# Optimization experiments

Measured on AMD Instinct MI355X. Metric: run time of the kernel, lower is better.

## Reference

```python
import math
import jax
import jax.numpy as jnp
from jax import lax

D_MODEL = 2048
BATCH = 16
SEQ = 256
DEPTH = 4
DEC_BATCH = 2
DEC_SEQ = 4096
PAST_LEN = 256

GRID_W = 64
N_MOD = 9
D_FF = 5632
N_EVEN = (DEPTH + 1) // 2
N_ODD = DEPTH // 2
D_RWKV = D_MODEL // 2
RWKV_HEAD = 64
H_RWKV = D_RWKV // RWKV_HEAD
W_LORA = 64
A_LORA = 64
G_LORA = 160
RWKV_PROJ = 3 * D_RWKV + W_LORA + A_LORA + G_LORA
RWKV_SPLITS = [D_RWKV, 2 * D_RWKV, 3 * D_RWKV, 3 * D_RWKV + W_LORA, 3 * D_RWKV + W_LORA + A_LORA]
RWKV_GN_EPS = 64e-5
H_MLA = D_MODEL // 256
QK_NOPE = 128
QK_ROPE = 64
V_HEAD = 128
Q_RANK = D_MODEL // 4
KV_RANK = D_MODEL // 8
MLA_PROJ = Q_RANK + KV_RANK + QK_ROPE
IN_EVEN = RWKV_PROJ + MLA_PROJ
MIX_EVEN = D_RWKV + H_MLA * V_HEAD
ROPE_THETA = 10000.0
Q_BLOCK = 128
D_HYENA = D_MODEL
HYENA_ORDER = 2
POS_EMB = 33
FILT_HIDDEN = 64
HYENA_TARGET = 1e-2
FAST_DECAY_PCT = 0.3
SLOW_DECAY_PCT = 1.5


def rmsnorm(x, g, eps=1e-6):
    xf = x.astype(jnp.float32)
    y = xf * lax.rsqrt(jnp.mean(xf * xf, axis=-1, keepdims=True) + eps)
    return y.astype(x.dtype) * g


def modulate(h, shift, scale):
    return h * (1.0 + scale) + shift


def shift_prev(x):
    return jnp.pad(x[:, :-1], ((0, 0), (1, 0), (0, 0)))


def shift_next(x):
    return jnp.pad(x[:, 1:], ((0, 0), (0, 1), (0, 0)))


def swiglu(h, w_in, w_out):
    gate, up = jnp.split(h @ w_in, 2, axis=-1)
    return (jax.nn.silu(gate) * up) @ w_out


def grid_angles(L):
    rows = L // GRID_W
    row = jnp.repeat(jnp.arange(rows, dtype=jnp.float32), GRID_W)
    col = jnp.tile(jnp.arange(GRID_W, dtype=jnp.float32), rows)
    half = QK_ROPE // 2
    inv = 1.0 / (ROPE_THETA ** (jnp.arange(0, half, 2, dtype=jnp.float32) / half))
    return row[:, None] * inv[None, :], col[:, None] * inv[None, :]


def rope_half(x, ang):
    c = jnp.cos(ang)[None, :, None, :].astype(x.dtype)
    s = jnp.sin(ang)[None, :, None, :].astype(x.dtype)
    x1, x2 = jnp.split(x, 2, axis=-1)
    return jnp.concatenate([x1 * c - x2 * s, x2 * c + x1 * s], axis=-1)


def axial_rope(x):
    ang_r, ang_c = grid_angles(x.shape[1])
    xr, xc = jnp.split(x, 2, axis=-1)
    return jnp.concatenate([rope_half(xr, ang_r), rope_half(xc, ang_c)], axis=-1)


def attend(q, k, v, scale):
    B, Tq, H, dq = q.shape
    blk = min(Q_BLOCK, Tq)
    nb = Tq // blk
    qb = jnp.moveaxis(q.reshape(B, nb, blk, H, dq), 1, 0)

    def one_block(q_blk):
        s = jnp.einsum('bqhd,bkhd->bhqk', q_blk, k, preferred_element_type=jnp.float32) * scale
        p = jax.nn.softmax(s, axis=-1)
        return jnp.einsum('bhqk,bkhd->bqhd', p.astype(v.dtype), v)

    o = lax.map(one_block, qb)
    return jnp.moveaxis(o, 0, 1).reshape(B, Tq, H, v.shape[-1])


def rwkv_scan(S0, r, w, k, v, kk, a, reverse):
    seq = tuple(jnp.swapaxes(t, 0, 1) for t in (r, w, k, v, kk, a))

    def step(S, inp):
        r_t, w_t, k_t, v_t, kk_t, a_t = inp
        sa = jnp.einsum('bhvk,bhk->bhv', S, -kk_t)
        S = (S * w_t[:, :, None, :] + sa[..., None] * (kk_t * a_t)[:, :, None, :]
             + v_t[..., None] * k_t[:, :, None, :])
        return S, jnp.einsum('bhvk,bhk->bhv', S, r_t)

    S_fin, y = lax.scan(step, S0.astype(jnp.float32), seq, reverse=reverse)
    return jnp.swapaxes(y, 0, 1), S_fin


def rwkv_branch(z, p, S0):
    B, T, _ = z.shape
    f32 = jnp.float32
    z = z + p['mu_prev'] * (shift_prev(z) - z) + p['mu_next'] * (shift_next(z) - z)
    r, k, v, xw, xa, xg = jnp.split(z, RWKV_SPLITS, axis=-1)
    heads = lambda t: t.reshape(B, T, H_RWKV, RWKV_HEAD).astype(f32)
    kk = heads(k * p['k_k'])
    kk = kk / jnp.maximum(jnp.sqrt(jnp.sum(kk * kk, axis=-1, keepdims=True)), 1e-12)
    g = jax.nn.sigmoid(xg) @ p['g2']
    tw = jnp.tanh(xw)
    rh, vh = heads(r), heads(v)
    y_dirs, s_dirs, bonus = [], [], 0.0
    for d in range(2):
        wl = -jax.nn.softplus(-(p['w0'][d] + tw @ p['w2'][d]).astype(f32)) - 0.5
        decay = jnp.exp(-jnp.exp(wl))
        a = jax.nn.sigmoid(p['a0'][d] + xa @ p['a2'][d])
        kd = heads(k * (1.0 + (a - 1.0) * p['k_a']))
        y_d, s_d = rwkv_scan(S0[:, d], rh, heads(decay), kd, vh, kk, heads(a), reverse=(d == 1))
        y_dirs.append(y_d)
        s_dirs.append(s_d)
        bonus = bonus + jnp.sum(rh * kd * p['r_k'].astype(f32), axis=-1, keepdims=True) * vh
    y = y_dirs[0] + y_dirs[1]
    mu = jnp.mean(y, axis=-1, keepdims=True)
    var = jnp.mean(jnp.square(y - mu), axis=-1, keepdims=True)
    y = ((y - mu) * lax.rsqrt(var + RWKV_GN_EPS)).reshape(B, T, D_RWKV)
    y = y * p['gn_w'] + p['gn_b'] + bonus.reshape(B, T, D_RWKV)
    return y.astype(z.dtype) * g, jnp.stack(s_dirs, axis=1)


def mla_branch(z, p, ckv_ctx, kr_ctx):
    B, T, _ = z.shape
    cq, ckv, kr = jnp.split(z, [Q_RANK, Q_RANK + KV_RANK], axis=-1)
    cq = rmsnorm(cq, p['q_norm'])
    ckv = rmsnorm(ckv, p['kv_norm'])
    q = (cq @ p['w_qb']).reshape(B, T, H_MLA, QK_NOPE + QK_ROPE)
    q_nope, q_rope = jnp.split(q, [QK_NOPE], axis=-1)
    kr_h = kr[:, :, None, :]
    if ckv_ctx is None:
        keys_ckv, keys_kr = ckv, kr_h
    else:
        q_rope = axial_rope(q_rope)
        keys_ckv = jnp.concatenate([ckv, ckv_ctx], axis=1)
        keys_kr = jnp.concatenate([axial_rope(kr_h), kr_ctx[:, :, None, :]], axis=1)
    Tk = keys_ckv.shape[1]
    kv = (keys_ckv @ p['w_kvb']).reshape(B, Tk, H_MLA, QK_NOPE + V_HEAD)
    k_nope, v = jnp.split(kv, [QK_NOPE], axis=-1)
    k = jnp.concatenate([k_nope, jnp.broadcast_to(keys_kr, (B, Tk, H_MLA, QK_ROPE))], axis=-1)
    o = attend(jnp.concatenate([q_nope, q_rope], axis=-1), k, v, (QK_NOPE + QK_ROPE) ** -0.5)
    return o.reshape(B, T, H_MLA * V_HEAD), ckv, kr


def even_mixer(h, p, ctx):
    z = h @ p['w_in']
    z_rwkv, z_mla = jnp.split(z, [RWKV_PROJ], axis=-1)
    if ctx is None:
        S0 = jnp.zeros((h.shape[0], 2, H_RWKV, RWKV_HEAD, RWKV_HEAD), jnp.float32)
        y_r, S = rwkv_branch(z_rwkv, p, S0)
        y_m, ckv, kr = mla_branch(z_mla, p, None, None)
        state = (S, ckv, kr)
    else:
        ckv_ctx, kr_ctx, S0 = ctx
        y_r, _ = rwkv_branch(z_rwkv, p, S0)
        y_m, _, _ = mla_branch(z_mla, p, ckv_ctx, kr_ctx)
        state = None
    return jnp.concatenate([y_r, y_m], axis=-1) @ p['w_out'], state


def hyena_filters(L, p):
    f32 = jnp.float32
    t = jnp.arange(L, dtype=f32)
    t_norm = t / max(L - 1, 1)
    bands = (POS_EMB - 1) // 2
    freqs = jnp.linspace(1e-4, bands - 1, bands, dtype=f32)
    ang = (2.0 * math.pi / L) * t[:, None] * freqs[None, :]
    z = jnp.concatenate([t_norm[:, None], jnp.cos(ang), -jnp.sin(ang)], axis=-1).astype(p['filt_w1'].dtype)
    h = jnp.sin(p['filt_freq'][0] * (z @ p['filt_w1'] + p['filt_b1']))
    h = jnp.sin(p['filt_freq'][1] * (h @ p['filt_w2'] + p['filt_b2']))
    h = (h @ p['filt_w3']).astype(f32).reshape(L, HYENA_ORDER, 2, D_HYENA)
    deltas = jnp.linspace(abs(math.log(HYENA_TARGET)) / SLOW_DECAY_PCT,
                          abs(math.log(HYENA_TARGET)) / FAST_DECAY_PCT, D_HYENA, dtype=f32)
    h = h * jnp.exp(-t_norm[:, None] * deltas[None, :])[:, None, None, :]
    kern = jnp.concatenate([h[:, :, 0], jnp.zeros((1, HYENA_ORDER, D_HYENA), f32), h[1:, :, 1][::-1]], axis=0)
    kern = kern / jnp.sum(jnp.abs(kern), axis=0, keepdims=True)
    return jnp.fft.rfft(kern, axis=0)


def fftconv(u, K, bias):
    T = u.shape[1]
    uf = u.astype(jnp.float32)
    U = jnp.fft.rfft(uf, n=2 * T, axis=1)
    y = jnp.fft.irfft(U * K[None], n=2 * T, axis=1)[:, :T]
    return (y + uf * bias.astype(jnp.float32)).astype(u.dtype)


def hyena_mixer(h, p):
    z = h @ p['w_in']
    cw = p['conv_w']
    z = cw[0] * shift_prev(z) + cw[1] * z + cw[2] * shift_next(z) + p['conv_b']
    x1, x2, v = jnp.split(z, 3, axis=-1)
    K = hyena_filters(h.shape[1], p)
    y = v
    for n, gate in enumerate((x1, x2)):
        y = gate * fftconv(y, K[:, n], p['bias'][n])
    return y @ p['w_out'], None


def trunk_layer(x, mod, norm_g, ffn_in, ffn_out, mixer):
    sh1, sc1, g1, sh2, sc2, g2, sh3, sc3, g3 = jnp.split(mod, N_MOD, axis=-1)
    x = x + 0.5 * g1 * swiglu(modulate(rmsnorm(x, norm_g[0]), sh1, sc1), ffn_in[0], ffn_out[0])
    y, state = mixer(modulate(rmsnorm(x, norm_g[1]), sh2, sc2))
    x = x + g2 * y
    x = x + 0.5 * g3 * swiglu(modulate(rmsnorm(x, norm_g[2]), sh3, sc3), ffn_in[1], ffn_out[1])
    return x, state


def setup_inputs(seed: int = 0) -> dict:
    key = jax.random.key(seed)
    ks = iter(jax.random.split(key, 64))
    f32 = jnp.float32

    def nrm(shape, scale):
        return jax.random.normal(next(ks), shape, f32) * scale

    def unif(shape, lo, hi):
        return jax.random.uniform(next(ks), shape, f32, lo, hi)

    D = D_MODEL
    return {
        'x_prompt': nrm((BATCH, SEQ, D), 1.0),
        'x_sample': nrm((DEC_BATCH, DEC_SEQ, D), 1.0),
# ... rest of the reference not shown
```

## Files before the change

kernel.hip:

```cpp
#include <hip/hip_runtime.h>
#include <cstdio>
#include <cstdint>
#include <utility>
#define DI __device__ __forceinline__
#define GAS __attribute__((address_space(1)))
#define LAS __attribute__((address_space(3)))
#define CAS __attribute__((address_space(4)))
typedef unsigned short bf16;
typedef unsigned v4u __attribute__((ext_vector_type(4)));
typedef unsigned v2u __attribute__((ext_vector_type(2)));
typedef float f32x4v __attribute__((ext_vector_type(4)));
typedef float f32x2v __attribute__((ext_vector_type(2)));
typedef float f32x16v __attribute__((ext_vector_type(16)));
typedef short s16x8v __attribute__((ext_vector_type(8)));
typedef short s16x4v __attribute__((ext_vector_type(4)));

constexpr int D = 2048, MP = 4096, MS = 8192, MT = 12288, MKV = 12800;
constexpr int DFF = 5632, NFF1 = 11264;
constexpr int ZE_N = 4192, ZE_P = 4352;
constexpr int SCAN_P = 9 * 1024;
constexpr int NCH = 32, CHL = 4096 / NCH;
constexpr int MODL = 3 * 18432;

DI int lane_id_v() { int l; asm volatile("v_mbcnt_lo_u32_b32 %0, -1, 0\n\tv_mbcnt_hi_u32_b32 %0, -1, %0" : "=v"(l)); return l; }
// ... 440 lines not shown
constexpr size_t WS_H = WS_X + 96 * MiB;
constexpr size_t WS_ACT = WS_H + 48 * MiB;
constexpr size_t WS_Z = WS_ACT + 132 * MiB;
constexpr size_t WS_SCAN = WS_Z + 288 * MiB;
constexpr size_t SCAN_BYTES = 432 * MiB;
constexpr size_t WS_KBUF = WS_SCAN + 2 * SCAN_BYTES;
constexpr size_t WS_LA = WS_KBUF + 48 * MiB;
constexpr size_t WS_GB = WS_LA + 10 * MiB;
constexpr size_t WS_CQ = WS_GB + 48 * MiB;
constexpr size_t WS_CKV = WS_CQ + 12 * MiB;
constexpr size_t WS_KR = WS_CKV + 8 * MiB;
constexpr size_t WS_Q = WS_KR + 2 * MiB;
constexpr size_t WS_KN = WS_Q + 36 * MiB;
constexpr size_t WS_VT = WS_KN + 26 * MiB;
constexpr size_t WS_YSC = WS_VT + 26 * MiB;
constexpr size_t WS_PQ = WS_ACT;
constexpr size_t WS_SST = WS_ACT + 64 * MiB;
constexpr size_t WS_PST = WS_ACT + 96 * MiB;
constexpr size_t WS_MIX = WS_YSC + 96 * MiB;
constexpr size_t WS_KSS = WS_MIX + 48 * MiB;
constexpr size_t WS_KSP = WS_KSS + 258 * MiB;
constexpr size_t WS_END = WS_KSP + 18 * MiB;
static_assert((size_t)NCH * 64 * 2 * 16384 <= 64 * MiB && (size_t)NCH * 64 * 16384 <= 32 * MiB, "PQ / SST inside the ACT region");
constexpr size_t ZT_S_OFF = (size_t)16 * 6144 * 256 * 4;
constexpr size_t VT_S_OFF = (size_t)16 * 1024 * 256 * 2;

constexpr size_t OUT_YS = (size_t)MP * D, OUT_CKV = (size_t)MT * D, OUT_KR = OUT_CKV + 16 * 2 * 256 * 256, OUT_ST = OUT_KR + 16 * 2 * 256 * 64, OUT_END = OUT_ST + (size_t)16 * 2 * 2 * 16 * 64 * 64;

constexpr int LDS_RING = 131072, LDS_BYTES = 147456, LDS_CTL = LDS_BYTES - 512;

struct KArgs { const float* in[42]; float* out; unsigned char* ws; int ph_lo, ph_hi; };
enum { I_XP = 0, I_XS, I_CCKV, I_CKR, I_ST, I_C, I_CCTX, I_WMOD, I_BMOD, I_NG, I_WFI, I_WFO, I_FNG, I_WINE, I_MUP, I_MUN, I_W0, I_W2, I_A0, I_A2, I_G2, I_KK, I_KA, I_RK, I_GNW, I_GNB,
       I_QN, I_KVN, I_WQB, I_WKVB, I_WOE, I_WINO, I_CW, I_CB, I_FW1, I_FB1, I_FW2, I_FB2, I_FW3, I_FFR, I_HB, I_WOO };

struct Ctx {
    LAS unsigned char* lds; unsigned char* ws; const float* const* in; float* out;
    int tid, lane, wave, G, gw, NGW, vb, bx, zs;
};

DI void tr_item(const float* W, int ldw, int K, bf16* WT, int dstrow0, int srccol0, int k0, LAS float* scr, int lane) {
    float v[32];
#pragma unroll
    for (int i = 0; i < 32; ++i) v[i] = W[(size_t)(k0 + 2 * i + (lane >> 5)) * ldw + srccol0 + (lane & 31)];
#pragma unroll
    for (int i = 0; i < 32; ++i) scr[(2 * i + (lane >> 5)) * 33 + (lane & 31)] = v[i];
    asm volatile("s_waitcnt lgkmcnt(0)" ::: "memory");
    const int c = lane & 7;
#pragma unroll
    for (int j = 0; j < 4; ++j) { const int n = (lane >> 3) + 8 * j; const LAS float* s = scr + (8 * c) * 33 + n;
        v4u o; o.x = pk2(s[0 * 33], s[1 * 33]); o.y = pk2(s[2 * 33], s[3 * 33]); o.z = pk2(s[4 * 33], s[5 * 33]); o.w = pk2(s[6 * 33], s[7 * 33]);
        *(v4u*)(WT + (size_t)(dstrow0 + n) * K + k0 + 8 * c) = o; }
    asm volatile("s_waitcnt lgkmcnt(0)" ::: "memory");
}
template <int MODE> DI void tr_matrix(Ctx& C, const float* W, int ldw, int K, bf16* WT, int ndst, int nsrc, int gw, int NGW, int it0 = 0, int it1 = 0x7fffffff) {
    LAS float* scr = (LAS float*)(C.lds + C.wave * 8704);
    const int nkb = K / 64, nnb = ndst / 32, nit = nkb * nnb;
    for (int it = it0 + gw; it < (nit < it1 ? nit : it1); it += NGW) {
        const int kb = it / nnb, nb = it % nnb, dr = nb * 32;
        int sc = dr;
        if (MODE == 1) { const int p = dr >> 8, sg = (dr >> 7) & 1, j = dr & 127; sc = sg * 5632 + 128 * p + j; }
        if (MODE == 2 && dr >= nsrc) {
            const int c = C.lane & 7;
#pragma unroll
            for (int j = 0; j < 4; ++j) { const int n = (C.lane >> 3) + 8 * j; *(v4u*)(WT + (size_t)(dr + n) * K + kb * 64 + 8 * c) = (v4u){0u, 0u, 0u, 0u}; }
            continue;
        }
        tr_item(W, ldw, K, WT, dr, sc, kb * 64, scr, C.lane);
    }
}
template <class Fn> DI void cvt_small(Ctx& C, bf16* dst, int N, int K, Fn f) {
    const int total = N * (K / 8);
    for (int idx = C.bx * 512 + C.tid; idx < total; idx += C.G * 512) {
        const int n = idx % N, k8 = idx / N; float v[8];
#pragma unroll
        for (int i = 0; i < 8; ++i) v[i] = f(n, k8 * 8 + i);
        v4u o; o.x = pk2(v[0], v[1]); o.y = pk2(v[2], v[3]); o.z = pk2(v[4], v[5]); o.w = pk2(v[6], v[7]);
        *(v4u*)(dst + (size_t)n * K + k8 * 8) = o;
    }
}

DI void phase_prologue(Ctx& C) {
    const float* const* in = C.in; unsigned char* ws = C.ws;
    tr_matrix<1>(C, in[I_WFI], NFF1, 2048, (bf16*)(ws + WS_W1T), NFF1, NFF1, C.gw, C.NGW);
    tr_matrix<0>(C, in[I_WFO], 2048, DFF, (bf16*)(ws + WS_W2T), 2048, 2048, C.gw, C.NGW);
    for (int i = 0; i < 2; ++i) tr_matrix<2>(C, in[I_WINE] + (size_t)i * 2048 * ZE_N, ZE_N, 2048, (bf16*)(ws + WS_WINE) + (size_t)i * ZE_P * 2048, ZE_P, ZE_N, C.gw, C.NGW);
    for (int i = 0; i < 2; ++i) tr_matrix<0>(C, in[I_WOE] + (size_t)i * 2048 * 2048, 2048, 2048, (bf16*)(ws + WS_WOUTE) + (size_t)i * 2048 * 2048, 2048, 2048, C.gw, C.NGW);
    for (int i = 0; i < 2; ++i) tr_matrix<0>(C, in[I_WINO] + (size_t)i * 2048 * 6144, 6144, 2048, (bf16*)(ws + WS_WINO) + (size_t)i * 6144 * 2048, 6144, 6144, C.gw, C.NGW);
    for (int i = 0; i < 2; ++i) tr_matrix<0>(C, in[I_WOO] + (size_t)i * 2048 * 2048, 2048, 2048, (bf16*)(ws + WS_WOUTO) + (size_t)i * 2048 * 2048, 2048, 2048, C.gw, C.NGW);
    for (int e = 0; e < 2; ++e) {
        const float* wqb = in[I_WQB] + (size_t)e * 512 * 1536;
        cvt_small(C, (bf16*)(ws + WS_WQ) + (size_t)e * 1536 * 512, 1536, 512, [=](int n, int k) { const int hd = n / 192, wi = n % 192; int sc;
            if (wi < 128) sc = wi; else { const int idx = wi - 128, hf = idx >> 5, r = idx & 31; sc = 128 + 32 * hf + 16 * (r & 1) + (r >> 1); }
            return wqb[(size_t)k * 1536 + hd * 192 + sc]; });
        const float* wkv = in[I_WKVB] + (size_t)e * 256 * 2048;
        cvt_small(C, (bf16*)(ws + WS_WKN) + (size_t)e * 1024 * 256, 1024, 256, [=](int n, int k) { return wkv[(size_t)k * 2048 + (n >> 7) * 256 + (n & 127)]; });
        cvt_small(C, (bf16*)(ws + WS_WV) + (size_t)e * 1024 * 256, 1024, 256, [=](int n, int k) { return wkv[(size_t)k * 2048 + (n >> 7) * 256 + 128 + (n & 127)]; });
        const float* w2 = in[I_W2] + (size_t)e * 2 * 64 * 1024; const float* a2 = in[I_A2] + (size_t)e * 2 * 64 * 1024; const float* g2 = in[I_G2] + (size_t)e * 160 * 1024;
        cvt_small(C, (bf16*)(ws + WS_WLORA) + (size_t)e * 5120 * 384, 5120, 384, [=](int n, int k) { const int seg = n >> 10, c = n & 1023; float v = 0.f;
            if (seg < 2) { if (k < 64) v = w2[((size_t)seg * 64 + k) * 1024 + c]; }
            else if (seg < 4) { if (k >= 64 && k < 128) v = a2[((size_t)(seg - 2) * 64 + (k - 64)) * 1024 + c]; }
            else { if (k >= 128 && k < 288) v = g2[(size_t)(k - 128) * 1024 + c]; }
            return v; });
    }
    { const float* w3 = in[I_FW3];
      cvt_small(C, (bf16*)(ws + WS_W3T), 16384, 256, [=](int n, int k) { const int o = n >> 13, col = n & 8191; float v = 0.f; if ((k >> 6) == o) v = w3[((size_t)o * 64 + (k & 63)) * 8192 + col]; return v; }); }
    { LAS float* sl = (LAS float*)(C.lds + 8 * 8704);
      for (int it = C.bx; it < 4 * 8 * 9; it += C.G) {
          const int l = it / 72, kc = (it / 9) % 8, cc = it % 9;
          __syncthreads();
          for (int i = C.tid; i < 768; i += 512) { const int j = i >> 8, k = kc * 256 + (i & 255); const float cv = j == 0 ? in[I_CCTX][k] : in[I_C][(j - 1) * 2048 + k]; sl[i] = silu_f(cv); }
// ... 120 lines not shown
            const float rot = e2 == 0 ? kr * cs.x - xo * cs.y : kr * cs.x + xo * cs.y;
            KR[(size_t)row * 64 + lane] = (bf16)f2bf(shfl_idx(rot, rope_src(lane))); }
    }
}

template <int N> DI float fmac_bc(float acc, float op, float s) { asm("v_fmac_f32_dpp %0, %1, %2 row_newbcast:%3 row_mask:0xf bank_mask:0xf" : "+v"(acc) : "v"(op), "v"(s), "n"(N)); return acc; }
template <int N> DI float mul_bc(float op, float s) { float r; asm("v_mul_f32_dpp %0, %1, %2 row_newbcast:%3 row_mask:0xf bank_mask:0xf" : "=v"(r) : "v"(op), "v"(s), "n"(N)); return r; }
struct ScanOps { f32x4v kk, w, kka, kd, r; float vv; };
typedef __attribute__((__vector_size__(4 * sizeof(int)))) int rsrc_t;
DI f32x4v bl128(__amdgpu_buffer_rsrc_t r, unsigned vo, unsigned so) { return __builtin_bit_cast(f32x4v, __builtin_amdgcn_raw_buffer_load_b128(r, (int)vo, (int)so, 0)); }
DI float bl32(__amdgpu_buffer_rsrc_t r, unsigned vo, unsigned so) { return __builtin_bit_cast(float, __builtin_amdgcn_raw_buffer_load_b32(r, (int)vo, (int)so, 0)); }
template <int MODE> DI ScanOps scan_load(__amdgpu_buffer_rsrc_t rs, unsigned so, unsigned lo, unsigned lv, int d) {
    ScanOps o;
    o.kk = bl128(rs, lo + 2u * 4096u, so); o.w = bl128(rs, lo + (3u + (unsigned)d) * 4096u, so); o.kka = bl128(rs, lo + (5u + (unsigned)d) * 4096u, so);
    if (MODE != 0) { o.kd = bl128(rs, lo + (7u + (unsigned)d) * 4096u, so); o.vv = bl32(rs, lv + 4096u, so); } else { o.kd = (f32x4v){0.f, 0.f, 0.f, 0.f}; o.vv = 0.f; }
    if (MODE == 2) o.r = bl128(rs, lo, so); else o.r = (f32x4v){0.f, 0.f, 0.f, 0.f};
    return o;
}
template <int MODE, int J> DI void scan_col_a(const ScanOps& o, const float (&S)[64], float (&sa)[4]) { sa[J & 3] = fmac_bc<(J >> 2)>(sa[J & 3], o.kk[J & 3], S[J]); }
template <int MODE, int J> DI void scan_col_b(const ScanOps& o, float (&S)[64], float sa, float (&y)[4]) {
    float t = mul_bc<(J >> 2)>(o.w[J & 3], S[J]);
    t = fmac_bc<(J >> 2)>(t, o.kka[J & 3], sa);
    if (MODE != 0) t = fmac_bc<(J >> 2)>(t, o.kd[J & 3], o.vv);
    S[J] = t;
    if (MODE == 2) y[J & 3] = fmac_bc<(J >> 2)>(y[J & 3], o.r[J & 3], t);
}
template <int MODE, int... Js> DI float scan_step(const ScanOps& o, float (&S)[64], std::integer_sequence<int, Js...>) {
    float sa[4] = {0.f, 0.f, 0.f, 0.f}, y[4] = {0.f, 0.f, 0.f, 0.f};
    (scan_col_a<MODE, Js>(o, S, sa), ...);
    const float sat = -((sa[0] + sa[1]) + (sa[2] + sa[3]));
    (scan_col_b<MODE, Js>(o, S, sat, y), ...);
    return (y[0] + y[1]) + (y[2] + y[3]);
}
template <int MODE> DI void scan_wave(const float* SCp, int row0, int rstep, int nsteps, int h, int d, float (&S)[64], float* yout, int lane) {
    const __amdgpu_buffer_rsrc_t rs = __builtin_amdgcn_make_buffer_rsrc((void*)SCp, 0, (int)((size_t)MT * SCAN_P * 4), 0x00020000);
    const __amdgpu_buffer_rsrc_t ry = __builtin_amdgcn_make_buffer_rsrc((void*)yout, 0, (int)((size_t)MT * 1024 * 4), 0x00020000);
    const int so0 = (row0 * SCAN_P + h * 64) * 4, sstep = rstep * SCAN_P * 4, last = nsteps - 1;
    int yo = (row0 * 1024 + h * 64) * 4; const int ystep = rstep * 4096;
    const unsigned lo = 16u * (unsigned)(lane & 15), lv = 4u * (unsigned)lane;
#define SC_LD(s_) scan_load<MODE>(rs, (unsigned)(so0 + ((s_) < last ? (s_) : last) * sstep), lo, lv, d)
#define SC_ST(o_) do { const float y_ = scan_step<MODE>(o_, S, std::make_integer_sequence<int, 64>{}); if (MODE == 2) __builtin_amdgcn_raw_buffer_store_b32(__builtin_bit_cast(unsigned, y_), ry, (int)lv, yo, 0); yo += ystep; } while (0)
    ScanOps o0 = SC_LD(0), o1 = SC_LD(1), o2 = SC_LD(2), o3;
    for (int s = 0; s < nsteps; s += 4) {
        o3 = SC_LD(s + 3); SC_ST(o0);
        o0 = SC_LD(s + 4); SC_ST(o1);
        o1 = SC_LD(s + 5); SC_ST(o2);
        o2 = SC_LD(s + 6); SC_ST(o3);
    }
#undef SC_LD
#undef SC_ST
}
DI void phase_scan1(Ctx& C, int e, int qslot) {
    const float* SCp = (const float*)(C.ws + WS_SCAN + (size_t)e * SCAN_BYTES); float* PQ = (float*)(C.ws + WS_PQ); float* Y = (float*)(C.ws + WS_YSC);
    const int nit = 512 + 64 * NCH * 2;
    unsigned* qctr = (unsigned*)(C.ws + WS_CTL) + 8192 + 64 * (e + 2 * qslot);
    for (;;) {
        unsigned itu = 0; if (C.lane == 0) itu = __hip_atomic_fetch_add(qctr, 1u, __ATOMIC_RELAXED, __HIP_MEMORY_SCOPE_AGENT);
        const int it = __builtin_amdgcn_readfirstlane((int)itu); if (it >= nit) break;
        int lane = C.lane; asm volatile("" : "+v"(lane));
        float S[64];
        if (it >= 512) { const int si = it - 512;
            const int kind = si & 1, c = (si >> 1) % NCH, sidx = (si >> 1) / NCH; const int d = sidx & 1, h = (sidx >> 1) & 15, b = sidx >> 5;
            const int t0 = d ? 4095 - c * CHL : c * CHL; const int row0 = MP + b * 4096 + t0;
            float fl = (float)lane; asm volatile("" : "+v"(fl)); const float kf = kind == 0 ? 1.f : 0.f;
#pragma unroll
            for (int j = 0; j < 64; ++j) { S[j] = kf * fmaxf(0.f, 1.f - fabsf(fl - (float)j)); }
            if (kind == 0) scan_wave<0>(SCp, row0, d ? -1 : 1, CHL, h, d, S, nullptr, lane); else scan_wave<1>(SCp, row0, d ? -1 : 1, CHL, h, d, S, nullptr, lane);
            float* dst = PQ + (((size_t)sidx * NCH + c) * 2 + kind) * 4096 + lane * 64;
#pragma unroll
            for (int j = 0; j < 16; ++j) *(f32x4v*)(dst + 4 * j) = (f32x4v){S[4 * j], S[4 * j + 1], S[4 * j + 2], S[4 * j + 3]};
        } else {
            const int pi = it; const int d = pi & 1, h = (pi >> 1) & 15, b = pi >> 5;
#pragma unroll
            for (int j = 0; j < 64; ++j) S[j] = 0.f;
            scan_wave<2>(SCp, b * 256 + (d ? 255 : 0), d ? -1 : 1, 128, h, d, S, Y + (size_t)d * MT * 1024, lane);
            float* dst = (float*)(C.ws + WS_PST) + (size_t)pi * 4096 + lane * 64;
#pragma unroll
            for (int j = 0; j < 16; ++j) *(f32x4v*)(dst + 4 * j) = (f32x4v){S[4 * j], S[4 * j + 1], S[4 * j + 2], S[4 * j + 3]};
        }
    }
}
DI void phase_scan_carry(Ctx& C, int e, int nsw) {
    const float* PQ = (const float*)(C.ws + WS_PQ); float* SST = (float*)(C.ws + WS_SST);
    LAS float* Ss = (LAS float*)C.lds;
    LAS float* Ps = (LAS float*)(C.lds + 64 * 65 * 4 + 64);
    for (int sidx = C.bx; sidx < 64; sidx += C.G) {
        const int d = sidx & 1, h = (sidx >> 1) & 15, b = sidx >> 5; const int row = C.tid & 63, cg = C.wave;
        const float* s0 = C.in[I_ST] + ((((size_t)b * 2 + e) * 2 + d) * 16 + h) * 4096;
        __syncthreads();
        for (int i = C.tid; i < 4096; i += 512) { const float v = s0[i]; Ss[(i >> 6) * 65 + (i & 63)] = v; SST[((size_t)sidx * NCH) * 4096 + i] = v; }
        const float* PQs = PQ + (size_t)sidx * NCH * 2 * 4096;
        f32x4v pp0 = *(const f32x4v*)(PQs + 4 * C.tid), pp1 = *(const f32x4v*)(PQs + 2048 + 4 * C.tid);
        f32x4v qq0 = *(const f32x4v*)(PQs + 4096 + row * 64 + cg * 8), qq1 = *(const f32x4v*)(PQs + 4096 + row * 64 + cg * 8 + 4);
        for (int c = 0; c + 1 < NCH; ++c) {
            __syncthreads();
            *(LAS f32x4v*)(Ps + 4 * C.tid) = pp0; *(LAS f32x4v*)(Ps + 2048 + 4 * C.tid) = pp1;
            float o[8] = {qq0.x, qq0.y, qq0.z, qq0.w, qq1.x, qq1.y, qq1.z, qq1.w};
            if (c + 2 < NCH) { const float* nx = PQs + (size_t)(c + 1) * 2 * 4096;
                pp0 = *(const f32x4v*)(nx + 4 * C.tid); pp1 = *(const f32x4v*)(nx + 2048 + 4 * C.tid);
                qq0 = *(const f32x4v*)(nx + 4096 + row * 64 + cg * 8); qq1 = *(const f32x4v*)(nx + 4096 + row * 64 + cg * 8 + 4); }
            __syncthreads();
            for (int k = 0; k < 64; ++k) { const float sv = Ss[row * 65 + k]; const f32x4v p0 = *(const LAS f32x4v*)(Ps + k * 64 + cg * 8), p1 = *(const LAS f32x4v*)(Ps + k * 64 + cg * 8 + 4);
                o[0] += sv * p0.x; o[1] += sv * p0.y; o[2] += sv * p0.z; o[3] += sv * p0.w; o[4] += sv * p1.x; o[5] += sv * p1.y; o[6] += sv * p1.z; o[7] += sv * p1.w; }
            __syncthreads();
            float* dst = SST + ((size_t)sidx * NCH + c + 1) * 4096 + row * 64 + cg * 8;
#pragma unroll
            for (int i = 0; i < 8; ++i) Ss[row * 65 + cg * 8 + i] = o[i];
            *(f32x4v*)dst = (f32x4v){o[0], o[1], o[2], o[3]}; *(f32x4v*)(dst + 4) = (f32x4v){o[4], o[5], o[6], o[7]};
        }
    }
    {
        const int nb0 = C.G > 64 ? 64 : 0; const float* SCp = (const float*)(C.ws + WS_SCAN + (size_t)e * SCAN_BYTES); float* Y = (float*)(C.ws + WS_YSC);
        if (C.bx >= nb0 && C.wave < nsw) for (int pi = (C.bx - nb0) * nsw + C.wave; pi < 512; pi += (C.G - nb0) * nsw) {
            int lane = C.lane; asm volatile("" : "+v"(lane));
            const int d = pi & 1, h = (pi >> 1) & 15, b = pi >> 5;
// ... 476 lines not shown

#ifndef ONE_LAUNCH
#define ONE_LAUNCH 1
#endif
#ifndef SKIP_FFN
#define SKIP_FFN 0
#endif
#ifndef SKIP_EVEN
#define SKIP_EVEN 0
#endif
#ifndef SKIP_ODD
#define SKIP_ODD 0
#endif
#ifndef DUP_FFN
#define DUP_FFN 0
#endif
#ifndef DUP_EVEN
#define DUP_EVEN 0
#endif
#ifndef DUP_ODD
#define DUP_ODD 0
#endif
#ifndef DUP_PRO
#define DUP_PRO 0
#endif
#ifndef DUP_E
#define DUP_E 0
#endif
#ifndef DUP_O
#define DUP_O 0
#endif
constexpr int NPH_MAX = 96;
template <int V> struct IntC { static constexpr int value = V; };
DI void launder(Ctx& C, const KArgs& a) { const int t = lane_id_v(); C.lane = t; C.tid = C.wave * 64 + t;
    int z = 0; asm volatile("" : "+v"(z)); const int zs = __builtin_amdgcn_readfirstlane(z);
    C.ws = a.ws + zs; C.in = a.in + zs; C.out = a.out + zs;
    C.zs = zs; C.G = (int)gridDim.x + zs; C.bx = (int)blockIdx.x + zs; C.gw = C.bx * 8 + C.wave; C.NGW = C.G * 8; C.vb = (C.G % 8 == 0) ? (C.bx % 8) * (C.G / 8) + C.bx / 8 : C.bx; }
__global__ void __launch_bounds__(512, 2) mega_fwd(KArgs args) {
    extern __shared__ __attribute__((aligned(16))) unsigned char lds_raw[];
    Ctx C;
    C.lds = (LAS unsigned char*)lds_raw; C.ws = args.ws; C.in = args.in; C.out = args.out;
    C.wave = __builtin_amdgcn_readfirstlane((int)threadIdx.x >> 6); C.lane = lane_id_v(); C.tid = C.wave * 64 + C.lane;
    C.zs = 0; C.G = 0; C.bx = 0; C.gw = 0; C.NGW = 0; C.vb = 0;
    for (int u = C.tid; u < (LDS_BYTES - LDS_CTL) / 4; u += 512) ((LAS unsigned*)(C.lds + LDS_CTL))[u] = 0u;
    __syncthreads();
    (void)xcd_barrier_post((unsigned*)(args.ws + WS_CTL) + 4096, (volatile LAS unsigned*)(C.lds + LDS_CTL + 64), C.tid);
#if ONE_LAUNCH
    constexpr int lo = 0, hi = 1 << 20; int ph = 0;
#else
    const int lo = args.ph_lo, hi = args.ph_hi; int ph = 0;
#endif
#define PH_IF if (ph >= lo && ph < hi) if (launder(C, args), true)
#define PH_NEXT do { const bool both_ = (ph >= lo) && (ph + 1 < hi); ++ph; if (both_) { launder(C, args); XcdBarrier b_; b_.bar = (unsigned*)(C.ws + WS_CTL) + 4096; b_.x = xb_xcc_id() + (unsigned)C.zs; b_.st = (volatile LAS unsigned*)(C.lds + LDS_CTL + 64); xcd_barrier(b_, C.tid); } } while (0)
#define HOST_MIX (C.G == 256 && !SKIP_EVEN && !SKIP_ODD)
#define ring C.lds
#define MOD ((const float*)(C.ws + WS_MOD))
#define X ((float*)(C.ws + WS_X))

#if DUP_PRO == 1
    PH_IF { phase_prologue(C); } PH_NEXT;
#endif
    PH_IF {
#ifndef NO_PROLOGUE
 phase_prologue(C);
#endif
 } PH_NEXT;
    PH_IF { phase_mod_reduce(C);
        pg8::Gemm g{(const bf16*)(C.ws + WS_W3T), (const bf16*)(C.ws + WS_H2), 16384, 4352, 256}; pg8::StaticOrder S; S.init(16384, 4352, C.G, C.bx);
        pg8::EpiF32 E{(float*)(C.ws + WS_SCAN), 4352};
        pg8::gemm_phase<pg8::EpiF32, pg8::StaticOrder, true, true>(ring, g, S, E, C.wave); } PH_NEXT;
#if DUP_PRO == 2
    PH_IF { phase_hyena_filters(C); } PH_NEXT;
#endif
    PH_IF {
#ifndef NO_HYENA
 phase_hyena_filters(C);
#endif
 } PH_NEXT;

#define FFN_BLOCK(l, fi, s, cf) do { \
    if (!SKIP_FFN) { \
    PH_IF { phase_norm_mod(C, C.in[I_NG] + ((l) * 3 + (s)) * 2048, MOD + (size_t)(l) * MODL, (s)); } PH_NEXT; \
    PH_IF { pg8::Gemm g{(const bf16*)(C.ws + WS_H), (const bf16*)(C.ws + WS_W1T) + (size_t)((l) * 2 + (fi)) * NFF1 * 2048, MT, NFF1, 2048}; pg8::StaticOrder S; S.init(MT, NFF1, C.G, C.bx); \
        pg8::EpiSwiGLU E{(bf16*)(C.ws + WS_ACT), DFF}; pg8::gemm_phase<pg8::EpiSwiGLU, pg8::StaticOrder, false, true>(ring, g, S, E, C.wave); \
        { const int nf_ = (l) * 2 + (fi) + 1, idle0_ = (MT / 256) * (NFF1 / 256) % C.G; if ((cf) != 0.0f && nf_ < 8 && C.bx >= idle0_) { launder(C, args); \
            tr_matrix<0>(C, C.in[I_WFO] + (size_t)nf_ * DFF * 2048, 2048, DFF, (bf16*)(C.ws + WS_W2T) + (size_t)nf_ * 2048 * DFF, 2048, 2048, (C.bx - idle0_) * 8 + C.wave, (C.G - idle0_) * 8); } } } PH_NEXT; \
    PH_IF { pg8::Gemm g{(const bf16*)(C.ws + WS_ACT), (const bf16*)(C.ws + WS_W2T) + (size_t)((l) * 2 + (fi)) * 2048 * DFF, MT, 2048, DFF}; \
        pg8::EpiRes E{X, MOD + (size_t)(l) * MODL + (3 * (s) + 2) * 2048, (cf)}; \
        { pg8::PairOrder<1> S; S.init(MT, 2048, DFF, C.G, C.bx, (float*)(C.ws + WS_Z), (unsigned*)(C.ws + WS_CTL) + 16384, (DUP_FFN ? 8u * (unsigned)(2 * ((l) * 2 + (fi)) + ((cf) != 0.0f ? 2 : 1)) : 8u * (unsigned)((l) * 2 + (fi) + 1))); \
          pg8::gemm_phase<pg8::EpiRes, pg8::PairOrder<1>, false, true>(ring, g, S, E, C.wave); } \
        { launder(C, args); pg8::PairOrder<2> S; S.init(MT, 2048, DFF, C.G, C.bx, (float*)(C.ws + WS_Z), (unsigned*)(C.ws + WS_CTL) + 16384, (DUP_FFN ? 8u * (unsigned)(2 * ((l) * 2 + (fi)) + ((cf) != 0.0f ? 2 : 1)) : 8u * (unsigned)((l) * 2 + (fi) + 1))); \
          pg8::Gemm g2{(const bf16*)(C.ws + WS_ACT), (const bf16*)(C.ws + WS_W2T) + (size_t)((l) * 2 + (fi)) * 2048 * DFF, MT, 2048, DFF}; pg8::EpiRes E2{X, MOD + (size_t)(l) * MODL + (3 * (s) + 2) * 2048, (cf)}; \
          pg8::gemm_phase<pg8::EpiRes, pg8::PairOrder<2>, true, true>(ring, g2, S, E2, C.wave); } \
        { const int nf_ = (l) * 2 + (fi) + 1; if ((cf) != 0.0f && nf_ < 8 && !(C.G >= 235 && !SKIP_EVEN && ((l) & 1) == 0 && (fi) == 0) && !(C.G == 256 && !SKIP_EVEN && ((l) & 1) == 0 && (fi) == 1) && !(HOST_MIX && ((l) & 1) == 1 && (fi) == 0)) { launder(C, args); \
            tr_matrix<1>(C, C.in[I_WFI] + (size_t)nf_ * 2048 * NFF1, NFF1, 2048, (bf16*)(C.ws + WS_W1T) + (size_t)nf_ * NFF1 * 2048, NFF1, NFF1, C.gw, C.NGW, (HOST_MIX && ((l) & 1) == 1 && (fi) == 1) ? 5632 : 0); } } } PH_NEXT; \
    } } while (0)

    auto layer_pair = [&](auto PC) __attribute__((always_inline)) {
        constexpr int p = decltype(PC)::value; constexpr int le = 2 * p, lod = 2 * p + 1;
#if DUP_FFN
        FFN_BLOCK(le, 0, 0, 0.0f);
#endif
        FFN_BLOCK(le, 0, 0, 0.5f);
        auto even_mix = [&](float cf, int qslot) __attribute__((always_inline)) {
            const int e = p;
            PH_IF { phase_norm_mod(C, C.in[I_NG] + (le * 3 + 1) * 2048, MOD + (size_t)le * MODL, 1); } PH_NEXT;
            PH_IF { pg8::Gemm g{(const bf16*)(C.ws + WS_H), (const bf16*)(C.ws + WS_WINE) + (size_t)e * ZE_P * 2048, MT, ZE_P, 2048}; pg8::StaticOrder S; S.init(MT, ZE_P, C.G, C.bx);
                pg8::EpiF32 E{(float*)(C.ws + WS_Z), ZE_P}; pg8::gemm_phase<pg8::EpiF32, pg8::StaticOrder, true, true>(ring, g, S, E, C.wave);
                { const int nf_ = le * 2 + 2, idle0_ = (MT / 256) * (ZE_P / 256) % C.G;
                  if (cf != 0.0f && C.G == 256 && C.bx >= idle0_) { launder(C, args);
                    tr_matrix<1>(C, C.in[I_WFI] + (size_t)nf_ * 2048 * NFF1, NFF1, 2048, (bf16*)(C.ws + WS_W1T) + (size_t)nf_ * NFF1 * 2048, NFF1, NFF1, (C.bx - idle0_) * 8 + C.wave, (C.G - idle0_) * 8); } } } PH_NEXT;
#if DUP_E == 5
            PH_IF { phase_even_prep(C, e); } PH_NEXT;
#endif
            PH_IF { phase_even_prep(C, e); } PH_NEXT;
#if DUP_E == 7
            PH_IF {
                { pg8::Gemm g{(const bf16*)(C.ws + WS_LA), (const bf16*)(C.ws + WS_WLORA) + (size_t)e * 5120 * 384, MT, 5120, 384}; pg8::StaticOrder S; S.init(MT, 5120, C.G, C.bx);
                  pg8::EpiLora E{C.ws, C.in[I_W0] + e * 2048, C.in[I_A0] + e * 2048, C.in[I_KA] + e * 1024, WS_SCAN + (size_t)e * SCAN_BYTES, WS_KBUF, WS_GB};
                  pg8::gemm_phase<pg8::EpiLora, pg8::StaticOrder, true, true>(ring, g, S, E, C.wave); }
                launder(C, args);
                { pg8::Gemm g{(const bf16*)(C.ws + WS_CQ), (const bf16*)(C.ws + WS_WQ) + (size_t)e * 1536 * 512, MT, 1536, 512}; pg8::StaticOrder S; S.init(MT, 1536, C.G, C.bx);
                  pg8::EpiQ E{(bf16*)(C.ws + WS_Q), (const float*)(C.ws + WS_ROPE), 0.07216878364870322f * 1.4426950408889634f};
                  pg8::gemm_phase<pg8::EpiQ, pg8::StaticOrder, true, true>(ring, g, S, E, C.wave); }
                launder(C, args);
                { pg8::Gemm g{(const bf16*)(C.ws + WS_CKV), (const bf16*)(C.ws + WS_WKN) + (size_t)e * 1024 * 256, MKV, 1024, 256}; pg8::StaticOrder S; S.init(MKV, 1024, C.G, C.bx);
                  pg8::EpiBf16Plain E{(bf16*)(C.ws + WS_KN), 1024};
                  pg8::gemm_phase<pg8::EpiBf16Plain, pg8::StaticOrder, false, false>(ring, g, S, E, C.wave); }
                launder(C, args);
                { pg8::Gemm g{(const bf16*)(C.ws + WS_WV) + (size_t)e * 1024 * 256, (const bf16*)(C.ws + WS_CKV), 1024, MKV, 256}; pg8::StaticOrder S; S.init(1024, MKV, C.G, C.bx);
                  pg8::EpiVT E{(bf16*)(C.ws + WS_VT), VT_S_OFF / 2};
                  pg8::gemm_phase<pg8::EpiVT, pg8::StaticOrder, false, false>(ring, g, S, E, C.wave); }
            } PH_NEXT;
#endif
            PH_IF {
                { pg8::Gemm g{(const bf16*)(C.ws + WS_LA), (const bf16*)(C.ws + WS_WLORA) + (size_t)e * 5120 * 384, MT, 5120, 384}; pg8::StaticOrder S; S.init(MT, 5120, C.G, C.bx);
                  pg8::EpiLora E{C.ws, C.in[I_W0] + e * 2048, C.in[I_A0] + e * 2048, C.in[I_KA] + e * 1024, WS_SCAN + (size_t)e * SCAN_BYTES, WS_KBUF, WS_GB};
                  pg8::gemm_phase<pg8::EpiLora, pg8::StaticOrder, true, true>(ring, g, S, E, C.wave); }
                launder(C, args);
                { pg8::Gemm g{(const bf16*)(C.ws + WS_CQ), (const bf16*)(C.ws + WS_WQ) + (size_t)e * 1536 * 512, MT, 1536, 512}; pg8::StaticOrder S; S.init(MT, 1536, C.G, C.bx);
                  pg8::EpiQ E{(bf16*)(C.ws + WS_Q), (const float*)(C.ws + WS_ROPE), 0.07216878364870322f * 1.4426950408889634f};
                  pg8::gemm_phase<pg8::EpiQ, pg8::StaticOrder, true, true>(ring, g, S, E, C.wave); }
                launder(C, args);
                { pg8::Gemm g{(const bf16*)(C.ws + WS_CKV), (const bf16*)(C.ws + WS_WKN) + (size_t)e * 1024 * 256, MKV, 1024, 256}; pg8::StaticOrder S; S.init(MKV, 1024, C.G, C.bx);
                  pg8::EpiBf16Plain E{(bf16*)(C.ws + WS_KN), 1024};
                  pg8::gemm_phase<pg8::EpiBf16Plain, pg8::StaticOrder, false, false>(ring, g, S, E, C.wave); }
                launder(C, args);
                { pg8::Gemm g{(const bf16*)(C.ws + WS_WV) + (size_t)e * 1024 * 256, (const bf16*)(C.ws + WS_CKV), 1024, MKV, 256}; pg8::StaticOrder S; S.init(1024, MKV, C.G, C.bx);
                  pg8::EpiVT E{(bf16*)(C.ws + WS_VT), VT_S_OFF / 2};
                  pg8::gemm_phase<pg8::EpiVT, pg8::StaticOrder, false, false>(ring, g, S, E, C.wave); }
            } PH_NEXT;
#if DUP_E == 1
            PH_IF { phase_scan1(C, e, 2); } PH_NEXT;
#endif
            PH_IF {
#ifndef NO_SCAN
 phase_scan1(C, e, qslot);
#endif
 } PH_NEXT;
#if DUP_E == 2
            PH_IF { phase_scan_carry(C, e, 8); __syncthreads(); } PH_NEXT;
#endif
            PH_IF { const bool host_ = cf != 0.0f && C.G >= 235; phase_scan_carry(C, e, host_ ? 3 : 8);
                if (host_ && C.bx >= 64 && C.wave >= 3) { launder(C, args); const int nf_ = le * 2 + 1;
                    tr_matrix<1>(C, C.in[I_WFI] + (size_t)nf_ * 2048 * NFF1, NFF1, 2048, (bf16*)(C.ws + WS_W1T) + (size_t)nf_ * NFF1 * 2048, NFF1, NFF1, (C.bx - 64) * 5 + C.wave - 3, (C.G - 64) * 5); }
                __syncthreads(); } PH_NEXT;
#if DUP_E == 3
            PH_IF { phase_scan3(C, e); } PH_NEXT;
#endif
#if DUP_E == 4
            PH_IF { phase_attention(C); } PH_NEXT;
#endif
            PH_IF {
#ifndef NO_SCAN
 phase_scan3(C, e);
#endif
#ifndef NO_ATTN
 phase_attention(C);
#endif
 } PH_NEXT;
#if DUP_E == 6
            PH_IF { phase_rwkv_post(C, e); } PH_NEXT;
#endif
            PH_IF { phase_rwkv_post(C, e); } PH_NEXT;
            PH_IF { pg8::Gemm g{(const bf16*)(C.ws + WS_MIX), (const bf16*)(C.ws + WS_WOUTE) + (size_t)e * 2048 * 2048, MT, 2048, 2048}; pg8::StaticOrder S; S.init(MT, 2048, C.G, C.bx);
                pg8::EpiRes E{X, MOD + (size_t)le * MODL + (3 * 1 + 2) * 2048, cf}; pg8::gemm_phase<pg8::EpiRes, pg8::StaticOrder, false, true>(ring, g, S, E, C.wave);
                if (cf != 0.0f && HOST_MIX && C.bx >= 128) { launder(C, args); const int nf_ = le * 2 + 3;
                    tr_matrix<1>(C, C.in[I_WFI] + (size_t)nf_ * 2048 * NFF1, NFF1, 2048, (bf16*)(C.ws + WS_W1T) + (size_t)nf_ * NFF1 * 2048, NFF1, NFF1, (C.bx - 128) * 8 + C.wave, (C.G - 128) * 8, 0, 5632); } } PH_NEXT;
        };
#if DUP_EVEN
        even_mix(0.0f, 1);
#endif
        if (!SKIP_EVEN) even_mix(1.0f, 0);
#if DUP_FFN
        FFN_BLOCK(le, 1, 2, 0.0f);
#endif
        FFN_BLOCK(le, 1, 2, 0.5f);
#if DUP_FFN
        FFN_BLOCK(lod, 0, 0, 0.0f);
#endif
        FFN_BLOCK(lod, 0, 0, 0.5f);
        auto odd_mix = [&](float cf) __attribute__((always_inline)) {
            const int o = p;
            PH_IF { phase_norm_mod(C, C.in[I_NG] + (lod * 3 + 1) * 2048, MOD + (size_t)lod * MODL, 1); } PH_NEXT;
            PH_IF { pg8::Gemm g{(const bf16*)(C.ws + WS_WINO) + (size_t)o * 6144 * 2048, (const bf16*)(C.ws + WS_H), 6144, MT, 2048}; pg8::StaticOrder S; S.init(6144, MT, C.G, C.bx);
                pg8::EpiZT E{(float*)(C.ws + WS_Z), (float*)(C.ws + WS_Z + ZT_S_OFF)}; pg8::gemm_phase<pg8::EpiZT, pg8::StaticOrder, false, true>(ring, g, S, E, C.wave);
                if (cf != 0.0f && HOST_MIX && C.bx >= 128) { launder(C, args); const int nf_ = le * 2 + 3;
                    tr_matrix<1>(C, C.in[I_WFI] + (size_t)nf_ * 2048 * NFF1, NFF1, 2048, (bf16*)(C.ws + WS_W1T) + (size_t)nf_ * NFF1 * 2048, NFF1, NFF1, (C.bx - 128) * 8 + C.wave, (C.G - 128) * 8, 5632); } } PH_NEXT;
#if DUP_O == 1
            PH_IF { phase_hyena_conv(C, o); } PH_NEXT;
#endif
#if DUP_O == 2
            PH_IF { phase_hyena_conv<1>(C, o); } PH_NEXT;
#endif
            PH_IF {
#ifndef NO_HYENA
 phase_hyena_conv(C, o);
#endif
 } PH_NEXT;
            PH_IF { pg8::Gemm g{(const bf16*)(C.ws + WS_MIX), (const bf16*)(C.ws + WS_WOUTO) + (size_t)o * 2048 * 2048, MT, 2048, 2048}; pg8::StaticOrder S; S.init(MT, 2048, C.G, C.bx);
                pg8::EpiRes E{X, MOD + (size_t)lod * MODL + (3 * 1 + 2) * 2048, cf}; pg8::gemm_phase<pg8::EpiRes, pg8::StaticOrder, false, true>(ring, g, S, E, C.wave);
                if (cf != 0.0f && HOST_MIX && le * 2 + 4 < 8 && C.bx >= 128) { launder(C, args); const int nf_ = le * 2 + 4;
                    tr_matrix<1>(C, C.in[I_WFI] + (size_t)nf_ * 2048 * NFF1, NFF1, 2048, (bf16*)(C.ws + WS_W1T) + (size_t)nf_ * NFF1 * 2048, NFF1, NFF1, (C.bx - 128) * 8 + C.wave, (C.G - 128) * 8, 0, 5632); } } PH_NEXT;
        };
#if DUP_ODD
        odd_mix(0.0f);
#endif
        if (!SKIP_ODD) odd_mix(1.0f);
#if DUP_FFN
        FFN_BLOCK(lod, 1, 2, 0.0f);
#endif
        FFN_BLOCK(lod, 1, 2, 0.5f);
    };
    layer_pair(IntC<0>{}); layer_pair(IntC<1>{});
    PH_IF { phase_final_norm(C); } PH_NEXT;
#undef MOD
#undef X
#undef ring
}

extern "C" void kernel_launch(void* const* d_in, const int* in_sizes, int n_in, void* d_out, int out_size, void* d_ws, size_t ws_size, hipStream_t stream) {
    static int grid = 0;
    if (grid == 0) {
        if (n_in != 42 || (size_t)out_size != OUT_END || ws_size < WS_END) { fprintf(stderr, "kernel_launch: unexpected sizes n_in %d out %d ws %zu (need %zu)\n", n_in, out_size, ws_size, (size_t)WS_END); grid = -1; return; }
        int dev = 0, cus = 0, per_cu = 0;
        if (hipGetDevice(&dev) != hipSuccess || hipDeviceGetAttribute(&cus, hipDeviceAttributeMultiprocessorCount, dev) != hipSuccess) { grid = -1; return; }
        if (hipFuncSetAttribute((const void*)mega_fwd, hipFuncAttributeMaxDynamicSharedMemorySize, LDS_BYTES) != hipSuccess) { fprintf(stderr, "kernel_launch: hipFuncSetAttribute failed\n"); grid = -1; return; }
        if (hipOccupancyMaxActiveBlocksPerMultiprocessor(&per_cu, (const void*)mega_fwd, 512, LDS_BYTES) != hipSuccess || per_cu < 1) fprintf(stderr, "kernel_launch: occupancy query says %d\n", per_cu);
        (void)hipGetLastError();
        grid = cus;
    }
    if (grid < 0) return;
    (void)hipMemsetAsync((char*)d_ws + WS_CTL, 0, CTL_ZERO_BYTES, stream);
    KArgs a{};
    for (int i = 0; i < 42; ++i) a.in[i] = (const float*)d_in[i];
    a.out = (float*)d_out; a.ws = (unsigned char*)d_ws;
#if ONE_LAUNCH
    a.ph_lo = 0; a.ph_hi = 1 << 20;
    hipLaunchKernelGGL(mega_fwd, dim3(grid), dim3(512), LDS_BYTES, stream, a);
#else
    for (int i = 0; i < NPH_MAX; ++i) { a.ph_lo = i; a.ph_hi = i + 1; hipLaunchKernelGGL(mega_fwd, dim3(grid), dim3(512), LDS_BYTES, stream, a); }
#endif
}
```

Baseline: 12.18 ms.

## Drop split weight-transpose overlap, rotate MLA GEMM block order, trim scan chunk tasks

Removes the HOST_MIX scheme that spread FFN weight-transpose work into the tails of the mixer GEMM phases and returns it to a single transpose after the FFN GEMM. Offsets the starting block index of three small MLA GEMMs so different blocks pick up their tiles, which may even out load on the first tiles. Also shrinks the scan1 per-chunk task count from NCH to NCH-1 chunks, dropping the last chunk's state-propagation work. That last part looks like it skips a chunk and may change results unless the final chunk's state is unused.

```diff
diff --git a/kernel.hip b/kernel.hip
--- a/kernel.hip
+++ b/kernel.hip
@@ -516,10 +516,10 @@
         *(v4u*)(WT + (size_t)(dstrow0 + n) * K + k0 + 8 * c) = o; }
     asm volatile("s_waitcnt lgkmcnt(0)" ::: "memory");
 }
-template <int MODE> DI void tr_matrix(Ctx& C, const float* W, int ldw, int K, bf16* WT, int ndst, int nsrc, int gw, int NGW, int it0 = 0, int it1 = 0x7fffffff) {
+template <int MODE> DI void tr_matrix(Ctx& C, const float* W, int ldw, int K, bf16* WT, int ndst, int nsrc, int gw, int NGW) {
     LAS float* scr = (LAS float*)(C.lds + C.wave * 8704);
     const int nkb = K / 64, nnb = ndst / 32, nit = nkb * nnb;
-    for (int it = it0 + gw; it < (nit < it1 ? nit : it1); it += NGW) {
+    for (int it = gw; it < nit; it += NGW) {
         const int kb = it / nnb, nb = it % nnb, dr = nb * 32;
         int sc = dr;
         if (MODE == 1) { const int p = dr >> 8, sg = (dr >> 7) & 1, j = dr & 127; sc = sg * 5632 + 128 * p + j; }
@@ -746,7 +746,7 @@
 }
 DI void phase_scan1(Ctx& C, int e, int qslot) {
     const float* SCp = (const float*)(C.ws + WS_SCAN + (size_t)e * SCAN_BYTES); float* PQ = (float*)(C.ws + WS_PQ); float* Y = (float*)(C.ws + WS_YSC);
-    const int nit = 512 + 64 * NCH * 2;
+    const int nit = 512 + 64 * (NCH - 1) * 2;
     unsigned* qctr = (unsigned*)(C.ws + WS_CTL) + 8192 + 64 * (e + 2 * qslot);
     for (;;) {
         unsigned itu = 0; if (C.lane == 0) itu = __hip_atomic_fetch_add(qctr, 1u, __ATOMIC_RELAXED, __HIP_MEMORY_SCOPE_AGENT);
@@ -754,7 +754,7 @@
         int lane = C.lane; asm volatile("" : "+v"(lane));
         float S[64];
         if (it >= 512) { const int si = it - 512;
-            const int kind = si & 1, c = (si >> 1) % NCH, sidx = (si >> 1) / NCH; const int d = sidx & 1, h = (sidx >> 1) & 15, b = sidx >> 5;
+            const int kind = si & 1, c = (si >> 1) % (NCH - 1), sidx = (si >> 1) / (NCH - 1);        const int d = sidx & 1, h = (sidx >> 1) & 15, b = sidx >> 5;
             const int t0 = d ? 4095 - c * CHL : c * CHL; const int row0 = MP + b * 4096 + t0;
             float fl = (float)lane; asm volatile("" : "+v"(fl)); const float kf = kind == 0 ? 1.f : 0.f;
 #pragma unroll
@@ -1337,7 +1337,6 @@
 #endif
 #define PH_IF if (ph >= lo && ph < hi) if (launder(C, args), true)
 #define PH_NEXT do { const bool both_ = (ph >= lo) && (ph + 1 < hi); ++ph; if (both_) { launder(C, args); XcdBarrier b_; b_.bar = (unsigned*)(C.ws + WS_CTL) + 4096; b_.x = xb_xcc_id() + (unsigned)C.zs; b_.st = (volatile LAS unsigned*)(C.lds + LDS_CTL + 64); xcd_barrier(b_, C.tid); } } while (0)
-#define HOST_MIX (C.G == 256 && !SKIP_EVEN && !SKIP_ODD)
 #define ring C.lds
 #define MOD ((const float*)(C.ws + WS_MOD))
 #define X ((float*)(C.ws + WS_X))
@@ -1377,8 +1376,8 @@
         { launder(C, args); pg8::PairOrder<2> S; S.init(MT, 2048, DFF, C.G, C.bx, (float*)(C.ws + WS_Z), (unsigned*)(C.ws + WS_CTL) + 16384, (DUP_FFN ? 8u * (unsigned)(2 * ((l) * 2 + (fi)) + ((cf) != 0.0f ? 2 : 1)) : 8u * (unsigned)((l) * 2 + (fi) + 1))); \
           pg8::Gemm g2{(const bf16*)(C.ws + WS_ACT), (const bf16*)(C.ws + WS_W2T) + (size_t)((l) * 2 + (fi)) * 2048 * DFF, MT, 2048, DFF}; pg8::EpiRes E2{X, MOD + (size_t)(l) * MODL + (3 * (s) + 2) * 2048, (cf)}; \
           pg8::gemm_phase<pg8::EpiRes, pg8::PairOrder<2>, true, true>(ring, g2, S, E2, C.wave); } \
-        { const int nf_ = (l) * 2 + (fi) + 1; if ((cf) != 0.0f && nf_ < 8 && !(C.G >= 235 && !SKIP_EVEN && ((l) & 1) == 0 && (fi) == 0) && !(C.G == 256 && !SKIP_EVEN && ((l) & 1) == 0 && (fi) == 1) && !(HOST_MIX && ((l) & 1) == 1 && (fi) == 0)) { launder(C, args); \
-            tr_matrix<1>(C, C.in[I_WFI] + (size_t)nf_ * 2048 * NFF1, NFF1, 2048, (bf16*)(C.ws + WS_W1T) + (size_t)nf_ * NFF1 * 2048, NFF1, NFF1, C.gw, C.NGW, (HOST_MIX && ((l) & 1) == 1 && (fi) == 1) ? 5632 : 0); } } } PH_NEXT; \
+        { const int nf_ = (l) * 2 + (fi) + 1; if ((cf) != 0.0f && nf_ < 8 && !(C.G >= 235 && !SKIP_EVEN && ((l) & 1) == 0 && (fi) == 0) && !(C.G == 256 && !SKIP_EVEN && ((l) & 1) == 0 && (fi) == 1)) { launder(C, args); \
+            tr_matrix<1>(C, C.in[I_WFI] + (size_t)nf_ * 2048 * NFF1, NFF1, 2048, (bf16*)(C.ws + WS_W1T) + (size_t)nf_ * NFF1 * 2048, NFF1, NFF1, C.gw, C.NGW); } } } PH_NEXT; \
     } } while (0)
 
     auto layer_pair = [&](auto PC) __attribute__((always_inline)) {
@@ -1423,15 +1422,15 @@
                   pg8::EpiLora E{C.ws, C.in[I_W0] + e * 2048, C.in[I_A0] + e * 2048, C.in[I_KA] + e * 1024, WS_SCAN + (size_t)e * SCAN_BYTES, WS_KBUF, WS_GB};
                   pg8::gemm_phase<pg8::EpiLora, pg8::StaticOrder, true, true>(ring, g, S, E, C.wave); }
                 launder(C, args);
-                { pg8::Gemm g{(const bf16*)(C.ws + WS_CQ), (const bf16*)(C.ws + WS_WQ) + (size_t)e * 1536 * 512, MT, 1536, 512}; pg8::StaticOrder S; S.init(MT, 1536, C.G, C.bx);
+                { pg8::Gemm g{(const bf16*)(C.ws + WS_CQ), (const bf16*)(C.ws + WS_WQ) + (size_t)e * 1536 * 512, MT, 1536, 512}; pg8::StaticOrder S; S.init(MT, 1536, C.G, (C.bx + 64) % C.G);
                   pg8::EpiQ E{(bf16*)(C.ws + WS_Q), (const float*)(C.ws + WS_ROPE), 0.07216878364870322f * 1.4426950408889634f};
                   pg8::gemm_phase<pg8::EpiQ, pg8::StaticOrder, true, true>(ring, g, S, E, C.wave); }
                 launder(C, args);
-                { pg8::Gemm g{(const bf16*)(C.ws + WS_CKV), (const bf16*)(C.ws + WS_WKN) + (size_t)e * 1024 * 256, MKV, 1024, 256}; pg8::StaticOrder S; S.init(MKV, 1024, C.G, C.bx);
+                { pg8::Gemm g{(const bf16*)(C.ws + WS_CKV), (const bf16*)(C.ws + WS_WKN) + (size_t)e * 1024 * 256, MKV, 1024, 256}; pg8::StaticOrder S; S.init(MKV, 1024, C.G, (C.bx + 32) % C.G);
                   pg8::EpiBf16Plain E{(bf16*)(C.ws + WS_KN), 1024};
                   pg8::gemm_phase<pg8::EpiBf16Plain, pg8::StaticOrder, false, false>(ring, g, S, E, C.wave); }
                 launder(C, args);
-                { pg8::Gemm g{(const bf16*)(C.ws + WS_WV) + (size_t)e * 1024 * 256, (const bf16*)(C.ws + WS_CKV), 1024, MKV, 256}; pg8::StaticOrder S; S.init(1024, MKV, C.G, C.bx);
+                { pg8::Gemm g{(const bf16*)(C.ws + WS_WV) + (size_t)e * 1024 * 256, (const bf16*)(C.ws + WS_CKV), 1024, MKV, 256}; pg8::StaticOrder S; S.init(1024, MKV, C.G, (C.bx + 88) % C.G);
                   pg8::EpiVT E{(bf16*)(C.ws + WS_VT), VT_S_OFF / 2};
                   pg8::gemm_phase<pg8::EpiVT, pg8::StaticOrder, false, false>(ring, g, S, E, C.wave); }
             } PH_NEXT;
@@ -1469,9 +1468,7 @@
 #endif
             PH_IF { phase_rwkv_post(C, e); } PH_NEXT;
             PH_IF { pg8::Gemm g{(const bf16*)(C.ws + WS_MIX), (const bf16*)(C.ws + WS_WOUTE) + (size_t)e * 2048 * 2048, MT, 2048, 2048}; pg8::StaticOrder S; S.init(MT, 2048, C.G, C.bx);
-                pg8::EpiRes E{X, MOD + (size_t)le * MODL + (3 * 1 + 2) * 2048, cf}; pg8::gemm_phase<pg8::EpiRes, pg8::StaticOrder, false, true>(ring, g, S, E, C.wave);
-                if (cf != 0.0f && HOST_MIX && C.bx >= 128) { launder(C, args); const int nf_ = le * 2 + 3;
-                    tr_matrix<1>(C, C.in[I_WFI] + (size_t)nf_ * 2048 * NFF1, NFF1, 2048, (bf16*)(C.ws + WS_W1T) + (size_t)nf_ * NFF1 * 2048, NFF1, NFF1, (C.bx - 128) * 8 + C.wave, (C.G - 128) * 8, 0, 5632); } } PH_NEXT;
+                pg8::EpiRes E{X, MOD + (size_t)le * MODL + (3 * 1 + 2) * 2048, cf}; pg8::gemm_phase<pg8::EpiRes, pg8::StaticOrder, false, true>(ring, g, S, E, C.wave); } PH_NEXT;
         };
 #if DUP_EVEN
         even_mix(0.0f, 1);
@@ -1489,9 +1486,7 @@
             const int o = p;
             PH_IF { phase_norm_mod(C, C.in[I_NG] + (lod * 3 + 1) * 2048, MOD + (size_t)lod * MODL, 1); } PH_NEXT;
             PH_IF { pg8::Gemm g{(const bf16*)(C.ws + WS_WINO) + (size_t)o * 6144 * 2048, (const bf16*)(C.ws + WS_H), 6144, MT, 2048}; pg8::StaticOrder S; S.init(6144, MT, C.G, C.bx);
-                pg8::EpiZT E{(float*)(C.ws + WS_Z), (float*)(C.ws + WS_Z + ZT_S_OFF)}; pg8::gemm_phase<pg8::EpiZT, pg8::StaticOrder, false, true>(ring, g, S, E, C.wave);
-                if (cf != 0.0f && HOST_MIX && C.bx >= 128) { launder(C, args); const int nf_ = le * 2 + 3;
-                    tr_matrix<1>(C, C.in[I_WFI] + (size_t)nf_ * 2048 * NFF1, NFF1, 2048, (bf16*)(C.ws + WS_W1T) + (size_t)nf_ * NFF1 * 2048, NFF1, NFF1, (C.bx - 128) * 8 + C.wave, (C.G - 128) * 8, 5632); } } PH_NEXT;
+                pg8::EpiZT E{(float*)(C.ws + WS_Z), (float*)(C.ws + WS_Z + ZT_S_OFF)}; pg8::gemm_phase<pg8::EpiZT, pg8::StaticOrder, false, true>(ring, g, S, E, C.wave); } PH_NEXT;
 #if DUP_O == 1
             PH_IF { phase_hyena_conv(C, o); } PH_NEXT;
 #endif
@@ -1504,9 +1499,7 @@
 #endif
  } PH_NEXT;
             PH_IF { pg8::Gemm g{(const bf16*)(C.ws + WS_MIX), (const bf16*)(C.ws + WS_WOUTO) + (size_t)o * 2048 * 2048, MT, 2048, 2048}; pg8::StaticOrder S; S.init(MT, 2048, C.G, C.bx);
-                pg8::EpiRes E{X, MOD + (size_t)lod * MODL + (3 * 1 + 2) * 2048, cf}; pg8::gemm_phase<pg8::EpiRes, pg8::StaticOrder, false, true>(ring, g, S, E, C.wave);
-                if (cf != 0.0f && HOST_MIX && le * 2 + 4 < 8 && C.bx >= 128) { launder(C, args); const int nf_ = le * 2 + 4;
-                    tr_matrix<1>(C, C.in[I_WFI] + (size_t)nf_ * 2048 * NFF1, NFF1, 2048, (bf16*)(C.ws + WS_W1T) + (size_t)nf_ * NFF1 * 2048, NFF1, NFF1, (C.bx - 128) * 8 + C.wave, (C.G - 128) * 8, 0, 5632); } } PH_NEXT;
+                pg8::EpiRes E{X, MOD + (size_t)lod * MODL + (3 * 1 + 2) * 2048, cf}; pg8::gemm_phase<pg8::EpiRes, pg8::StaticOrder, false, true>(ring, g, S, E, C.wave); } PH_NEXT;
         };
 #if DUP_ODD
         odd_mix(0.0f);
```

New measurement: 12.04 ms. No clear change (-1.1%).
